# Kernel optimization log

Measured on AMD Instinct MI355X. Metric: run time of the kernel, lower is better.

The kernel has to match this reference:

```python
import jax, jax.numpy as jnp
from jax import lax
import numpy as np

D_MODEL = 2048
BATCH = 2
SEQ = 4096
DEPTH = 1

CTX_LEN = 256
GRID_W = 64
D_MIX = D_MODEL
D_LRU = D_MIX // 2
LRU_BLOCKS = 8
LRU_BS = D_LRU // LRU_BLOCKS
CONV_W = 4
LRU_C = 8.0
D_MV = D_MIX - D_LRU
M_HEADS = 8
M_DV = D_MV // M_HEADS
M_DK = M_DV // 2
D_MQK = M_HEADS * M_DK
CHUNK = 128
D_FF = ((8 * D_MODEL // 3 + 255) // 256) * 256
N_MOD = 9
EPS = 1e-6
HALF = 0.5
IN_WIDTHS = (D_LRU, D_LRU, D_MQK, D_MQK, D_MV, D_MV, 4 * M_HEADS)
D_IN = sum(IN_WIDTHS)
SPLITS = [int(s) for s in np.cumsum(IN_WIDTHS)[:-1]]


def rmsnorm(x, g):
    xf = x.astype(jnp.float32)
    y = xf * lax.rsqrt(jnp.mean(xf * xf, axis=-1, keepdims=True) + EPS)
    return (y * g.astype(jnp.float32)).astype(x.dtype)


def modulate(h, shift, scale):
    return h * (1 + scale) + shift


def swiglu(h, w_up, w_down):
    gate, up = jnp.split(h @ w_up, 2, axis=-1)
    return (jax.nn.silu(gate) * up) @ w_down


def centred_conv(x, w, b):
    T = x.shape[1]
    lo = CONV_W // 2
    xp = jnp.pad(x, ((0, 0), (lo, CONV_W - 1 - lo), (0, 0)))
    return b + sum(xp[:, k:k + T] * w[k] for k in range(CONV_W))


def linear_scan(a, bx, h0):
    bx = bx.at[:, 0].add(a[:, 0] * h0)

    def combine(l, r):
        al, bl = l
        ar, br = r
        return al * ar, ar * bl + br

    _, h = lax.associative_scan(combine, (a, bx), axis=1)
    return h


def rglru_dir(xc, w_r, b_r, w_i, b_i, lam, h0):
    B, T, _ = xc.shape
    xb = xc.reshape(B, T, LRU_BLOCKS, LRU_BS)
    r = jax.nn.sigmoid(jnp.einsum('btnc,ncd->btnd', xb, w_r).reshape(B, T, D_LRU) + b_r)
    i = jax.nn.sigmoid(jnp.einsum('btnc,ncd->btnd', xb, w_i).reshape(B, T, D_LRU) + b_i)
    log_a = -LRU_C * r * jax.nn.softplus(-lam.astype(jnp.float32))
    a = jnp.exp(log_a)
    mult = jnp.sqrt(-jnp.expm1(2.0 * log_a))
    return linear_scan(a, mult * i * xc, h0)


def rglru_bidir(u_lat, u_ctx, conv_w, conv_b, w_r, b_r, w_i, b_i, lam):
    f32 = jnp.float32
    xl = centred_conv(u_lat.astype(f32), conv_w, conv_b)
    xc = centred_conv(u_ctx.astype(f32), conv_w, conv_b)
    z = jnp.zeros((xc.shape[0], D_LRU), f32)

    def run(d, seq, h0):
        return rglru_dir(seq, w_r[d], b_r[d], w_i[d], b_i[d], lam[d], h0)

    hc_f = run(0, xc, z)
    hl_f = run(0, xl, hc_f[:, -1])
    hc_b = run(1, xc[:, ::-1], z)
    hl_b = run(1, xl[:, ::-1], hc_b[:, -1])
    return hl_f + hl_b[:, ::-1], hc_f + hc_b[:, ::-1]


def mlstm_dir(q, k, v, ig, fg, state0):
    B, H, T, DK = q.shape
    DV = v.shape[-1]
    nc = T // CHUNK

    def chunks(t):
        t = t.reshape((B, H, nc, CHUNK) + t.shape[3:])
        return jnp.moveaxis(t, 2, 0)

    log_f = jax.nn.log_sigmoid(fg)
    lower = jnp.tril(jnp.ones((CHUNK, CHUNK), dtype=bool))

    def step(state, xs):
        C, n, m = state
        qc, kc, vc, ic, lfc = xs
        bcum = jnp.cumsum(lfc, axis=-1)
        dmat = bcum[..., :, None] - bcum[..., None, :] + ic[..., None, :]
        dmat = jnp.where(lower, dmat, -jnp.inf)
        inter = bcum + m[..., None]
        m_row = jnp.maximum(inter, jnp.max(dmat, axis=-1))
        w = jnp.einsum('bhtk,bhsk->bhts', qc, kc) * jnp.exp(dmat - m_row[..., None])
        s_inter = jnp.exp(inter - m_row)
        num = s_inter[..., None] * jnp.einsum('bhvk,bhtk->bhtv', C, qc) + jnp.einsum('bhts,bhsv->bhtv', w, vc)
        den = s_inter * jnp.einsum('bhk,bhtk->bht', n, qc) + jnp.sum(w, axis=-1)
        h = num / jnp.maximum(jnp.abs(den), jnp.exp(-m_row))[..., None]
        b_last = bcum[..., -1]
        g = b_last[..., None] - bcum + ic
        m_new = jnp.maximum(b_last + m, jnp.max(g, axis=-1))
        decay = jnp.exp(b_last + m - m_new)
        wg = jnp.exp(g - m_new[..., None])
        C_new = decay[..., None, None] * C + jnp.einsum('bhs,bhsv,bhsk->bhvk', wg, vc, kc)
        n_new = decay[..., None] * n + jnp.einsum('bhs,bhsk->bhk', wg, kc)
        return (C_new, n_new, m_new), h

    state, hs = lax.scan(step, state0, (chunks(q), chunks(k), chunks(v), chunks(ig), chunks(log_f)))
    h = jnp.moveaxis(hs, 0, 2).reshape(B, H, T, DV)
    return h, state


def mlstm_prep(q, k, v, gt):
    f32 = jnp.float32
    B, T, _ = q.shape

    def heads(t, d):
        return t.astype(f32).reshape(B, T, M_HEADS, d).transpose(0, 2, 1, 3)

    gates = gt.astype(f32).reshape(B, T, 4, M_HEADS).transpose(2, 0, 3, 1)
    return heads(q, M_DK), heads(k, M_DK) * (M_DK ** -0.5), heads(v, M_DV), gates


def mlstm_bidir(lat, ctx_in):
    ql, kl, vl, gl = lat
    qc, kc, vc, gc = ctx_in
    B = qc.shape[0]
    f32 = jnp.float32
    zero = (jnp.zeros((B, M_HEADS, M_DV, M_DK), f32), jnp.zeros((B, M_HEADS, M_DK), f32),
            jnp.zeros((B, M_HEADS), f32))

    def fl(t):
        return jnp.flip(t, axis=2)

    hc_f, st_f = mlstm_dir(qc, kc, vc, gc[0], gc[1], zero)
    hl_f, _ = mlstm_dir(ql, kl, vl, gl[0], gl[1], st_f)
    hc_b, st_b = mlstm_dir(fl(qc), fl(kc), fl(vc), jnp.flip(gc[2], -1), jnp.flip(gc[3], -1), zero)
    hl_b, _ = mlstm_dir(fl(ql), fl(kl), fl(vl), jnp.flip(gl[2], -1), jnp.flip(gl[3], -1), st_b)
    return hl_f + fl(hl_b), hc_f + fl(hc_b)


def mlstm_headnorm(hh, gain):
    B, H, T, DV = hh.shape
    hh = hh * lax.rsqrt(jnp.mean(hh * hh, axis=-1, keepdims=True) + EPS)
    return hh.transpose(0, 2, 1, 3).reshape(B, T, H * DV) * gain.astype(jnp.float32)


def to_colmajor(t, rows):
    B, T, F = t.shape
    return t.reshape(B, rows, GRID_W, F).transpose(0, 2, 1, 3).reshape(B, T, F)


def from_colmajor(t, rows):
    B, T, F = t.shape
    return t.reshape(B, GRID_W, rows, F).transpose(0, 2, 1, 3).reshape(B, T, F)


def token_mix(h, hc, rows, is_last, w_in, b_mgate, lru_conv_w, lru_conv_b, lru_w_r, lru_b_r,
              lru_w_i, lru_b_i, lru_lam, mlstm_norm, w_out):
    lx, lg, q, k, v, o, gt = jnp.split(h @ w_in, SPLITS, axis=-1)
    lxc, lgc, qc, kc, vc, oc, gtc = jnp.split(hc @ w_in, SPLITS, axis=-1)
    f32 = jnp.float32
    rl, rc = rglru_bidir(lx, lxc, lru_conv_w, lru_conv_b, lru_w_r, lru_b_r, lru_w_i, lru_b_i, lru_lam)
    lru_lat = jax.nn.gelu(lg.astype(f32)) * rl
    cm = lambda t: to_colmajor(t, rows)
    ml, mc = mlstm_bidir(mlstm_prep(cm(q), cm(k), cm(v), cm(gt) + b_mgate),
                         mlstm_prep(qc, kc, vc, gtc + b_mgate))
    mls_lat = from_colmajor(mlstm_headnorm(ml, mlstm_norm), rows) * jax.nn.sigmoid(o.astype(f32))
    y = jnp.concatenate([lru_lat, mls_lat], axis=-1).astype(h.dtype) @ w_out
    if is_last:
        return y, None
    lru_c = jax.nn.gelu(lgc.astype(f32)) * rc
    mls_c = mlstm_headnorm(mc, mlstm_norm) * jax.nn.sigmoid(oc.astype(f32))
    yc = jnp.concatenate([lru_c, mls_c], axis=-1).astype(hc.dtype) @ w_out
    return y, yc


def layer(x, ctx, mod, mod_c, rows, is_last, ffn1_norm, ffn1_w_up, ffn1_w_down, mix_norm, w_in,
          b_mgate, lru_conv_w, lru_conv_b, lru_w_r, lru_b_r, lru_w_i, lru_b_i, lru_lam, mlstm_norm,
          w_out, ffn2_norm, ffn2_w_up, ffn2_w_down):
    sh1, sc1, g1, sh2, sc2, g2, sh3, sc3, g3 = jnp.split(mod, N_MOD, axis=-1)
    csh1, csc1, cg1, csh2, csc2, cg2, csh3, csc3, cg3 = jnp.split(mod_c, N_MOD, axis=-1)
    x = x + HALF * g1 * swiglu(modulate(rmsnorm(x, ffn1_norm), sh1, sc1), ffn1_w_up, ffn1_w_down)
    ctx = ctx + HALF * cg1 * swiglu(modulate(rmsnorm(ctx, ffn1_norm), csh1, csc1), ffn1_w_up, ffn1_w_down)
    h = modulate(rmsnorm(x, mix_norm), sh2, sc2)
    hc = modulate(rmsnorm(ctx, mix_norm), csh2, csc2)
    y, yc = token_mix(h, hc, rows, is_last, w_in, b_mgate, lru_conv_w, lru_conv_b, lru_w_r, lru_b_r,
                      lru_w_i, lru_b_i, lru_lam, mlstm_norm, w_out)
    x = x + g2 * y
    x = x + HALF * g3 * swiglu(modulate(rmsnorm(x, ffn2_norm), sh3, sc3), ffn2_w_up, ffn2_w_down)
    if not is_last:
        ctx = ctx + cg2 * yc
        ctx = ctx + HALF * cg3 * swiglu(modulate(rmsnorm(ctx, ffn2_norm), csh3, csc3), ffn2_w_up, ffn2_w_down)
    return x, ctx


def setup_inputs(seed: int = 0) -> dict:
    key = jax.random.key(seed)
    ks = jax.random.split(key, 32)
    f32 = jnp.float32

    def nrm(k, shape, s):
        return jax.random.normal(k, shape, f32) * s

    x = nrm(ks[0], (BATCH, SEQ, D_MODEL), 1.0)
    c = nrm(ks[1], (BATCH, D_MODEL), 1.0)
    ctx = nrm(ks[2], (BATCH, CTX_LEN, D_MODEL), 1.0)
    c_ctx = nrm(ks[3], (D_MODEL,), 1.0)
    ada_w = nrm(ks[4], (DEPTH, D_MODEL, N_MOD * D_MODEL), 0.5 * D_MODEL ** -0.5)
    ada_b = nrm(ks[5], (DEPTH, N_MOD * D_MODEL), 0.01)
    ffn1_norm = 1.0 + nrm(ks[6], (DEPTH, D_MODEL), 0.01)
    ffn1_w_up = nrm(ks[7], (DEPTH, D_MODEL, 2 * D_FF), D_MODEL ** -0.5)
    ffn1_w_down = nrm(ks[8], (DEPTH, D_FF, D_MODEL), D_FF ** -0.5)
    mix_norm = 1.0 + nrm(ks[9], (DEPTH, D_MODEL), 0.01)
    w_in = nrm(ks[10], (DEPTH, D_MODEL, D_IN), D_MODEL ** -0.5)
    f_off = jnp.stack([jnp.zeros((M_HEADS,), f32), jnp.linspace(3.0, 6.0, M_HEADS, dtype=f32)])
    b_mgate = (nrm(ks[11], (DEPTH, 2, 2, M_HEADS), 0.1) + f_off).reshape(DEPTH, 4 * M_HEADS)
    lru_conv_w = nrm(ks[12], (DEPTH, CONV_W, D_LRU), CONV_W ** -0.5)
    lru_conv_b = nrm(ks[13], (DEPTH, D_LRU), 0.01)
    lru_w_r = nrm(ks[14], (DEPTH, 2, LRU_BLOCKS, LRU_BS, LRU_BS), LRU_BS ** -0.5)
    lru_b_r = nrm(ks[15], (DEPTH, 2, D_LRU), 0.01)
    lru_w_i = nrm(ks[16], (DEPTH, 2, LRU_BLOCKS, LRU_BS, LRU_BS), LRU_BS ** -0.5)
    lru_b_i = nrm(ks[17], (DEPTH, 2, D_LRU), 0.01)
    a0 = jax.random.uniform(ks[18], (DEPTH, 2, D_LRU), f32, minval=0.9, maxval=0.999)
    lru_lam = jnp.log(a0) - jnp.log1p(-a0)
    mlstm_norm = 1.0 + nrm(ks[19], (DEPTH, D_MV), 0.01)
    w_out = nrm(ks[20], (DEPTH, D_MIX, D_MODEL), D_MIX ** -0.5)
    ffn2_norm = 1.0 + nrm(ks[21], (DEPTH, D_MODEL), 0.01)
    ffn2_w_up = nrm(ks[22], (DEPTH, D_MODEL, 2 * D_FF), D_MODEL ** -0.5)
# ... rest of the reference not shown
```

## Files before the change

### kernel.hip

```cpp
#include <hip/hip_runtime.h>
#include <hip/hip_cooperative_groups.h>
#include <cstdio>
#include <cstdint>
namespace cg = cooperative_groups;
#define STAGE 99
#define PROBE 0
namespace pg8 {
#define PG8_LAS __attribute__((address_space(3)))
typedef unsigned short bf16_t;
typedef short bf16x8 __attribute__((ext_vector_type(8)));
typedef float f32x4 __attribute__((ext_vector_type(4)));
typedef unsigned u32x4 __attribute__((ext_vector_type(4)));
constexpr int BM = 256, BK = 64, HALF = 128, HTB = HALF * BK * 2  , STAGE_BYTES = 8 * HTB, NXCD = 8, WGM = 8;

__host__ __device__ __forceinline__ int lds_byte(int r, int c) { const int st = (r >> 4) * 2 + (c >> 5), rr = r & 15, cc = c & 31, ob = rr * 64 + cc * 2; return st * 1024 + (ob ^ (((ob >> 9) & 1) << 5)); }
__host__ __device__ __forceinline__ void stage_rc(int b, int& R, int& C) { const int st = b / 1024, sb = b % 1024, swz = sb ^ (((sb >> 9) & 1) << 5); R = (st >> 1) * 16 + swz / 64; C = (st & 1) * 32 + (swz % 64) / 2; }
__host__ __device__ __forceinline__ int perm32(int rho) { const int n = rho >> 4, i = rho & 15; return 8 * (i >> 2) + 4 * n + (i & 3); }

struct Unit { int pm, pn; };
struct Gemm { const bf16_t* A; const bf16_t* Bt; int M, N, K; };

struct StaticOrder {
    int nM, nN, nwg, G, c;
    __host__ __device__ void init(int M, int N, int G_, int c_) { nM = M / BM; nN = N / BM; nwg = nM * nN; G = G_; c = c_; }
    __host__ __device__ bool next(int i, Unit& u) const {
        const long L = (long)i * G + c; if (L >= nwg) return false;
        int wgid = (int)L; { const int q = nwg / NXCD, r = nwg % NXCD, xcd = wgid % NXCD, off = wgid / NXCD; wgid = (xcd < r ? xcd * (q + 1) : r * (q + 1) + (xcd - r) * q) + off; }
        const int nig = WGM * nN, gid = wgid / nig, fm = gid * WGM, gsz = (nM - fm) < WGM ? (nM - fm) : WGM;
        u.pm = fm + ((wgid % nig) % gsz); u.pn = (wgid % nig) / gsz; return true;
    }
    __device__ __forceinline__ void a_ready(const Unit&) const {}
    __device__ __forceinline__ void done(const Unit&) const {}
};

__device__ __forceinline__ unsigned cvt_pk_bf16(float lo, float hi) { unsigned r; asm volatile("v_cvt_pk_bf16_f32 %0, %1, %2" : "=v"(r) : "v"(lo), "v"(hi)); return r; }
typedef float f32x2 __attribute__((ext_vector_type(2)));
__device__ __forceinline__ f32x2 gelu_pk(f32x2 v) {
    const f32x2 av = __builtin_elementwise_abs(v), d = av * 0.2316418882f + 1.0f;
    f32x2 t; t.x = __builtin_amdgcn_rcpf(d.x); t.y = __builtin_amdgcn_rcpf(d.y);
    f32x2 q = t * 0.5307027145f + (-0.7265760135f); q = q * t + 0.7107068705f; q = q * t + (-0.142248368f); q = q * t + 0.127414796f; q = q * t;
    const f32x2 s = (v * v) * (-0.72134752044f);
    f32x2 e; e.x = __builtin_amdgcn_exp2f(s.x); e.y = __builtin_amdgcn_exp2f(s.y);
    const f32x2 m = v * (q * e), r = v - m;
    f32x2 o; o.x = v.x < 0.f ? m.x : r.x; o.y = v.y < 0.f ? m.y : r.y; return o;
}

template <class Epi, class Sched, bool ALIGN_EPI = false, bool SP2 = false>
__device__ __forceinline__ void gemm_phase(PG8_LAS unsigned char* lds, const Gemm g, const Sched& S, const Epi& E) {
    const int tid = threadIdx.x, wid = __builtin_amdgcn_readfirstlane(tid >> 6), lane = tid & 63, wr = wid >> 2, wc = wid & 3, fr = lane & 15, fq = lane >> 4;
    const int K = g.K, nt = K / BK;
    unsigned voffA[2], voffB[2];
#pragma unroll
    for (int i = 0; i < 2; ++i) { int R, C; stage_rc(tid * 16 + i * 8192, R, C); const int Rb = Epi::PERM ? ((R & ~31) + perm32(R & 31)) : R;
        voffA[i] = (unsigned)(R * K + C) * 2u; voffB[i] = (unsigned)(Rb * K + C) * 2u; }
    const size_t kstep = (size_t)(BK * 2);
    const size_t hstep = (size_t)HALF * K * 2;
    const size_t tstep = 2 * hstep;
    const unsigned ldsw = (unsigned)wid * 1024u;
    const int aoff = lds_byte(wr * 64 + fr, fq * 8), boff = lds_byte(wc * 32 + fr, fq * 8);
#define PG8_SA(b, h) (((b) * 2 + (h)) * HTB)
#define PG8_SB(b, h) ((4 + (b) * 2 + (h)) * HTB)
#define PG8_STAGE(bufoff, gbase, voff) do { _Pragma("unroll") for (int _i = 0; _i < 2; ++_i) \
        __builtin_amdgcn_global_load_lds((const unsigned*)((const char*)(gbase) + (voff)[_i]), (PG8_LAS unsigned*)(lds + (bufoff) + ldsw + _i * 8192), 16, 0, 0); } while (0)
#define PG8_LDA(dst, b, h) do { _Pragma("unroll") for (int m = 0; m < 4; ++m) _Pragma("unroll") for (int k = 0; k < 2; ++k) dst[m][k] = *(const PG8_LAS bf16x8*)(lds + PG8_SA(b, h) + aoff + m * 2048 + k * 1024); } while (0)
#define PG8_LDB(dst, b, h) do { _Pragma("unroll") for (int n = 0; n < 2; ++n) _Pragma("unroll") for (int k = 0; k < 2; ++k) dst[n][k] = *(const PG8_LAS bf16x8*)(lds + PG8_SB(b, h) + boff + n * 2048 + k * 1024); } while (0)
#define PG8_MMA(ai, bj, At, Bt) do { __builtin_amdgcn_s_setprio(1); _Pragma("unroll") for (int m = 0; m < 4; ++m) _Pragma("unroll") for (int n = 0; n < 2; ++n) _Pragma("unroll") for (int k = 0; k < 2; ++k) \
        acc[ai][bj][m][n] = __builtin_amdgcn_mfma_f32_16x16x32_bf16(Bt[n][k], At[m][k], acc[ai][bj][m][n], 0, 0, 0); __builtin_amdgcn_s_setprio(0); } while (0)
#define PG8_WAIT_V(n) asm volatile("s_waitcnt vmcnt(" #n ")" ::: "memory")
#define PG8_WAIT_L(n) asm volatile("s_waitcnt lgkmcnt(" #n ")" ::: "memory")
#define PG8_BAR __builtin_amdgcn_s_barrier()
#define PG8_SCHED __builtin_amdgcn_sched_barrier(0)
    Unit cur, nxt; int ui = 0;
    if (!S.next(0, cur)) return;
    f32x4 acc[2][2][4][2];
#pragma unroll
    for (int a = 0; a < 2; ++a)
#pragma unroll
        for (int b = 0; b < 2; ++b)
#pragma unroll
            for (int m = 0; m < 4; ++m)
#pragma unroll
                for (int n = 0; n < 2; ++n) acc[a][b][m][n] = (f32x4){0.f, 0.f, 0.f, 0.f};
    bf16x8 At[4][2], B0[2][2], B1[2][2];
    const char* cA = (const char*)g.A + (size_t)cur.pm * tstep; const char* cB = (const char*)g.Bt + (size_t)cur.pn * tstep;
    S.a_ready(cur);
    if constexpr (SP2) {
        PG8_STAGE(PG8_SB(0, 0), cB, voffB); PG8_STAGE(PG8_SB(0, 1), cB + hstep, voffB); PG8_STAGE(PG8_SA(0, 0), cA, voffA); PG8_STAGE(PG8_SA(0, 1), cA + hstep, voffA);
        if (wr == 1) PG8_BAR;
        PG8_WAIT_V(2); PG8_BAR;
        PG8_STAGE(PG8_SB(1, 0), cB + kstep, voffB); PG8_STAGE(PG8_SA(1, 0), cA + kstep, voffA); PG8_STAGE(PG8_SB(1, 1), cB + hstep + kstep, voffB);
        PG8_WAIT_V(6); PG8_BAR;
    } else {
        PG8_STAGE(PG8_SB(0, 0), cB, voffB); PG8_STAGE(PG8_SA(0, 0), cA, voffA); PG8_STAGE(PG8_SB(0, 1), cB + hstep, voffB); PG8_STAGE(PG8_SA(0, 1), cA + hstep, voffA);
        if (wr == 1) PG8_BAR;
        PG8_WAIT_V(4); PG8_BAR;
        PG8_STAGE(PG8_SB(1, 0), cB + kstep, voffB); PG8_STAGE(PG8_SA(1, 0), cA + kstep, voffA); PG8_STAGE(PG8_SB(1, 1), cB + hstep + kstep, voffB);
        PG8_WAIT_V(6); PG8_BAR;
    }
    for (;;) {
        const bool has_next = S.next(ui + 1, nxt);
        const char* nA = has_next ? (const char*)g.A + (size_t)nxt.pm * tstep : cA; const char* nB = has_next ? (const char*)g.Bt + (size_t)nxt.pn * tstep : cB;
        for (int t = 0; t < nt; t += 2) {
            const bool last = (t == nt - 2);
            const char* a1 = cA + (size_t)(t + 1) * kstep;
            const char* a2 = last ? nA : cA + (size_t)(t + 2) * kstep; const char* b2 = last ? nB : cB + (size_t)(t + 2) * kstep;
            const char* a3 = a2 + kstep; const char* b3 = b2 + kstep;
            if (last && has_next) S.a_ready(nxt);
            if constexpr (SP2) {
            PG8_LDB(B0, 0, 0); PG8_LDB(B1, 0, 1); PG8_SCHED; PG8_LDA(At, 0, 0); PG8_STAGE(PG8_SA(1, 1), a1 + hstep, voffA);
            PG8_WAIT_V(8); PG8_WAIT_L(0); PG8_BAR; PG8_MMA(0, 0, At, B0); PG8_MMA(0, 1, At, B1); PG8_BAR; PG8_SCHED;
            PG8_LDA(At, 0, 1); PG8_STAGE(PG8_SB(0, 0), b2, voffB); PG8_STAGE(PG8_SB(0, 1), b2 + hstep, voffB); PG8_STAGE(PG8_SA(0, 0), a2, voffA);
            PG8_WAIT_V(8); PG8_WAIT_L(0); PG8_BAR; PG8_MMA(1, 0, At, B0); PG8_MMA(1, 1, At, B1); PG8_BAR; PG8_SCHED;
            PG8_LDB(B0, 1, 0); PG8_LDB(B1, 1, 1); PG8_SCHED; PG8_LDA(At, 1, 0); PG8_STAGE(PG8_SA(0, 1), a2 + hstep, voffA);
            PG8_WAIT_V(8); PG8_WAIT_L(0); PG8_BAR; PG8_MMA(0, 0, At, B0); PG8_MMA(0, 1, At, B1); PG8_BAR; PG8_SCHED;
            PG8_LDA(At, 1, 1); PG8_STAGE(PG8_SB(1, 0), b3, voffB); PG8_STAGE(PG8_SB(1, 1), b3 + hstep, voffB); PG8_STAGE(PG8_SA(1, 0), a3, voffA);
            PG8_WAIT_V(8); PG8_WAIT_L(0); PG8_BAR; PG8_MMA(1, 0, At, B0); PG8_MMA(1, 1, At, B1); PG8_BAR; PG8_SCHED;
            } else {
            PG8_LDB(B0, 0, 0); PG8_SCHED; PG8_LDA(At, 0, 0); PG8_STAGE(PG8_SA(1, 1), a1 + hstep, voffA);
            PG8_WAIT_L(8); PG8_BAR; PG8_WAIT_L(0); PG8_MMA(0, 0, At, B0); PG8_BAR; PG8_SCHED;
            PG8_LDB(B1, 0, 1); PG8_STAGE(PG8_SB(0, 0), b2, voffB);
            PG8_BAR; PG8_WAIT_L(0); PG8_MMA(0, 1, At, B1); PG8_BAR;
            PG8_LDA(At, 0, 1); PG8_STAGE(PG8_SA(0, 0), a2, voffA);
            PG8_BAR; PG8_WAIT_L(0); PG8_MMA(1, 0, At, B0); PG8_BAR; PG8_SCHED;
            PG8_STAGE(PG8_SB(0, 1), b2 + hstep, voffB);
            PG8_WAIT_V(6); PG8_BAR; PG8_MMA(1, 1, At, B1); PG8_BAR;
            PG8_LDB(B0, 1, 0); PG8_SCHED; PG8_LDA(At, 1, 0); PG8_STAGE(PG8_SA(0, 1), a2 + hstep, voffA);
            PG8_WAIT_L(8); PG8_BAR; PG8_WAIT_L(0); PG8_MMA(0, 0, At, B0); PG8_BAR; PG8_SCHED;
            PG8_LDB(B1, 1, 1); PG8_STAGE(PG8_SB(1, 0), b3, voffB);
            PG8_BAR; PG8_WAIT_L(0); PG8_MMA(0, 1, At, B1); PG8_BAR;
            PG8_LDA(At, 1, 1); PG8_STAGE(PG8_SA(1, 0), a3, voffA);
            PG8_BAR; PG8_WAIT_L(0); PG8_MMA(1, 0, At, B0); PG8_BAR; PG8_SCHED;
            PG8_STAGE(PG8_SB(1, 1), b3 + hstep, voffB);
            PG8_WAIT_V(6); PG8_BAR; PG8_MMA(1, 1, At, B1); PG8_BAR;
            }
        }
        if constexpr (ALIGN_EPI) { if (wr == 0) PG8_BAR; }
        if constexpr (!Epi::AFTER_DRAIN) { E(acc, cur, wr, wc, fr, fq); S.done(cur); }
        if (!has_next) break;
#pragma unroll
        for (int a = 0; a < 2; ++a)
#pragma unroll
            for (int b = 0; b < 2; ++b)
#pragma unroll
                for (int m = 0; m < 4; ++m)
#pragma unroll
                    for (int n = 0; n < 2; ++n) acc[a][b][m][n] = (f32x4){0.f, 0.f, 0.f, 0.f};
        cur = nxt; cA = nA; cB = nB; ++ui;
        if constexpr (ALIGN_EPI) { if (wr == 1) PG8_BAR; }
    }
    PG8_WAIT_V(0);
    if constexpr (!ALIGN_EPI) { if (wr == 0) PG8_BAR; }
    PG8_BAR;
    if constexpr (Epi::AFTER_DRAIN) { E.fused(acc, cur, wr, wc, fr, fq, lds, wid, lane); S.done(cur); }
#undef PG8_SA
// ... 99 lines not shown
__device__ __forceinline__ float bfhi(unsigned w) { return __uint_as_float(w & 0xffff0000u); }
__device__ __forceinline__ float bf2f(unsigned short h) { return __uint_as_float((unsigned)h << 16); }
__device__ __forceinline__ float sigmoidf_(float x) { return 1.0f / (1.0f + __expf(-x)); }
__device__ __forceinline__ float siluf_(float x) { return x / (1.0f + __expf(-x)); }
__device__ __forceinline__ float logsigmoidf_(float x) { return fminf(x, 0.f) - log1pf(__expf(-fabsf(x))); }
__device__ __forceinline__ float gelu_tanhf_(float x) { const float u = 0.7978845608028654f * (x + 0.044715f * x * x * x); return 0.5f * x * (1.0f + tanhf(u)); }
__device__ __forceinline__ float wave_sum(float v) {
#pragma unroll
    for (int o = 1; o < 64; o <<= 1) v += __shfl_xor(v, o);
    return v;
}
__device__ __forceinline__ float wave_max(float v) {
#pragma unroll
    for (int o = 1; o < 64; o <<= 1) v = fmaxf(v, __shfl_xor(v, o));
    return v;
}
__device__ __forceinline__ float wave_incl_sum(float v, int lane) {
#pragma unroll
    for (int o = 1; o < 64; o <<= 1) { const float t = __shfl_up(v, o); if (lane >= o) v += t; }
    return v;
}
__device__ __forceinline__ float wave_incl_max(float v, int lane) {
#pragma unroll
    for (int o = 1; o < 64; o <<= 1) { const float t = __shfl_up(v, o); if (lane >= o) v = fmaxf(v, t); }
    return v;
}
__device__ __forceinline__ bf16x8 pack8(const float* p) {
    const f32x4 a = *(const f32x4*)p, b = *(const f32x4*)(p + 4);
    u32x4 w; w.x = pk2(a.x, a.y); w.y = pk2(a.z, a.w); w.z = pk2(b.x, b.y); w.w = pk2(b.z, b.w);
    return __builtin_bit_cast(bf16x8, w);
}
#define MFMA16(a, b, c) __builtin_amdgcn_mfma_f32_16x16x32_bf16((a), (b), (c), 0, 0, 0)

struct EpiSwiglu {
    static constexpr bool PERM = true, AFTER_DRAIN = false;
    bf16_t* O; int ldc;
    __device__ __forceinline__ void operator()(const f32x4 (&acc)[2][2][4][2], const pg8::Unit& u, int wr, int wc, int fr, int fq) const {
        const int row0 = u.pm * 256 + wr * 64 + fr, col0 = u.pn * 128 + wc * 32 + 8 * fq;
#pragma unroll
        for (int ai = 0; ai < 2; ++ai)
#pragma unroll
            for (int m = 0; m < 4; ++m) {
                bf16_t* rowp = O + (size_t)(row0 + ai * 128 + m * 16) * ldc + col0;
                const f32x4 g0 = acc[ai][0][m][0], g1 = acc[ai][0][m][1], u0 = acc[ai][1][m][0], u1 = acc[ai][1][m][1];
                u32x4 w;
                w.x = pk2(siluf_(g0[0]) * u0[0], siluf_(g0[1]) * u0[1]); w.y = pk2(siluf_(g0[2]) * u0[2], siluf_(g0[3]) * u0[3]);
                w.z = pk2(siluf_(g1[0]) * u1[0], siluf_(g1[1]) * u1[1]); w.w = pk2(siluf_(g1[2]) * u1[2], siluf_(g1[3]) * u1[3]);
                *(u32x4*)rowp = w;
            }
    }
};
struct EpiResid {
    static constexpr bool PERM = false, AFTER_DRAIN = false;
    const float* baseL; const float* baseC; float* out; const float* mod; int goff; float scale;
    __device__ __forceinline__ void operator()(const f32x4 (&acc)[2][2][4][2], const pg8::Unit& u, int wr, int wc, int fr, int fq) const {
        const int rowt = u.pm * 256; const int mr = rowt < ML ? (rowt >> 12) : 2;
        const float* bp = rowt < ML ? baseL : baseC - (size_t)ML * D;
        const float* gp = mod + (size_t)mr * NMOD + goff;
        const int col0 = u.pn * 256 + wc * 32 + 4 * fq;
#pragma unroll
        for (int bj = 0; bj < 2; ++bj)
#pragma unroll
            for (int n = 0; n < 2; ++n) {
                const int c = col0 + bj * 128 + n * 16;
                const f32x4 gv = *(const f32x4*)(gp + c) * scale;
#pragma unroll
                for (int ai = 0; ai < 2; ++ai)
#pragma unroll
                    for (int m = 0; m < 4; ++m) {
                        const size_t off = (size_t)(rowt + ai * 128 + wr * 64 + m * 16 + fr) * D + c;
                        const f32x4 bs = *(const f32x4*)(bp + off);
                        *(f32x4*)(out + off) = bs + gv * acc[ai][bj][m][n];
                    }
                asm volatile("" ::: "memory");
            }
    }
};
struct EpiInProj {
    static constexpr bool PERM = true, AFTER_DRAIN = false;
    bf16_t* P; float* G; const float* bm;
    __device__ __forceinline__ void operator()(const f32x4 (&acc)[2][2][4][2], const pg8::Unit& u, int wr, int wc, int fr, int fq) const {
        const int row0 = u.pm * 256 + wr * 64 + fr, col0 = u.pn * 256 + wc * 32 + 8 * fq;
        const bool gates = (u.pn == PC_GT / 256) && (wc == 0);
#pragma unroll
        for (int ai = 0; ai < 2; ++ai)
#pragma unroll
            for (int m = 0; m < 4; ++m) {
                const int row = row0 + ai * 128 + m * 16;
                bf16_t* rowp = P + (size_t)row * DINP + col0;
#pragma unroll
                for (int bj = 0; bj < 2; ++bj) {
                    const f32x4 v0 = acc[ai][bj][m][0], v1 = acc[ai][bj][m][1];
                    u32x4 w; w.x = pk2(v0[0], v0[1]); w.y = pk2(v0[2], v0[3]); w.z = pk2(v1[0], v1[1]); w.w = pk2(v1[2], v1[3]);
                    *(u32x4*)(rowp + bj * 128) = w;
                }
                if (gates) {
                    const f32x4 b0 = *(const f32x4*)(bm + 8 * fq), b1 = *(const f32x4*)(bm + 8 * fq + 4);
                    *(f32x4*)(G + (size_t)row * 32 + 8 * fq) = acc[ai][0][m][0] + b0;
                    *(f32x4*)(G + (size_t)row * 32 + 8 * fq + 4) = acc[ai][0][m][1] + b1;
                }
            }
    }
};

__device__ __forceinline__ void transpose_item(const float* __restrict__ W, int K, int N, bf16_t* __restrict__ WT, int k0, int n0, int drow0, float* scr, int lane) {
#pragma unroll 8
    for (int i = 0; i < 32; ++i) { const int kk = 2 * i + (lane >> 5); scr[kk * 33 + (lane & 31)] = W[(size_t)(k0 + kk) * N + n0 + (lane & 31)]; }
    __builtin_amdgcn_s_waitcnt(0); asm volatile("" ::: "memory");
    const int c = lane & 7;
#pragma unroll
    for (int j = 0; j < 4; ++j) { const int n = (lane >> 3) + 8 * j; const float* s = scr + (8 * c) * 33 + n;
        u32x4 o; o.x = pk2(s[0 * 33], s[1 * 33]); o.y = pk2(s[2 * 33], s[3 * 33]); o.z = pk2(s[4 * 33], s[5 * 33]); o.w = pk2(s[6 * 33], s[7 * 33]);
        *(u32x4*)(WT + (size_t)(drow0 + n) * K + k0 + 8 * c) = o; }
    __builtin_amdgcn_s_waitcnt(0); asm volatile("" ::: "memory");
}
__device__ __forceinline__ int swiglu_row(int n0) {
    return n0 < DFF ? 256 * (n0 >> 7) + (n0 & 127) : 256 * ((n0 - DFF) >> 7) + 128 + ((n0 - DFF) & 127);
}
constexpr int T_UP = 32 * 352, T_DN = 88 * 64, T_IN = 32 * 161, T_OUT = 32 * 64, T_G = 256;
constexpr int T_ALL = 2 * T_UP + 2 * T_DN + T_IN + T_OUT + T_G;
__device__ __forceinline__ void p0_item(const Args& a, int it, float* scr, int lane) {
    unsigned char* ws = a.ws;
    if (it < 2 * T_UP) { const int w = it >= T_UP; const int r = it - w * T_UP; const int kb = r / 352, nb = r % 352;
        transpose_item(a.in[w ? 22 : 7], D, 2 * DFF, (bf16_t*)(ws + (w ? WS_WUP2 : WS_WUP1)), 64 * kb, 32 * nb, swiglu_row(32 * nb), scr, lane); return; }
    it -= 2 * T_UP;
    if (it < 2 * T_DN) { const int w = it >= T_DN; const int r = it - w * T_DN; const int kb = r / 64, nb = r % 64;
        transpose_item(a.in[w ? 23 : 8], DFF, D, (bf16_t*)(ws + (w ? WS_WDN2 : WS_WDN1)), 64 * kb, 32 * nb, 32 * nb, scr, lane); return; }
    it -= 2 * T_DN;
    if (it < T_IN) { const int kb = it / 161, nb = it % 161; transpose_item(a.in[10], D, DIN, (bf16_t*)(ws + WS_WIN), 64 * kb, 32 * nb, 32 * nb, scr, lane); return; }
    it -= T_IN;
    if (it < T_OUT) { const int kb = it / 64, nb = it % 64; transpose_item(a.in[20], D, D, (bf16_t*)(ws + WS_WOUT), 64 * kb, 32 * nb, 32 * nb, scr, lane); return; }
    it -= T_OUT;
    { const int mi = it >> 3, sub = it & 7, g = mi >> 4, d = (mi >> 3) & 1, n = mi & 7;
      transpose_item(a.in[g ? 16 : 14] + (size_t)(d * 8 + n) * 16384, 128, 128, (bf16_t*)(ws + WS_WG) + (size_t)((n * 2 + d) * 2 + g) * 16384, 64 * (sub >> 2), 32 * (sub & 3), 32 * (sub & 3), scr, lane); }
}
__device__ __forceinline__ void phase0(const Args& a, unsigned char* lds, int tid, int lane, int wave) {
    const int G = gridDim.x, bx = blockIdx.x;
    float* sc = (float*)lds;
    float* red = (float*)(lds + 24576);
    float* mod = (float*)(a.ws + WS_MOD);
    if (bx < 144) {
        for (int i = tid; i < 3 * D; i += NTHR) { const int r = i >> 11, k = i & 2047; const float c = r < 2 ? a.in[1][r * D + k] : a.in[3][k]; sc[i] = siluf_(c); }
        __syncthreads();
        for (int it = bx; it < 144; it += G) {
            const float* w = a.in[4] + (size_t)(wave * 256) * NMOD + it * 128 + 2 * lane;
            float a00 = 0.f, a01 = 0.f, a10 = 0.f, a11 = 0.f, a20 = 0.f, a21 = 0.f;
#pragma unroll 8
            for (int k = 0; k < 256; ++k) {
                const float2 wv = *(const float2*)(w + (size_t)k * NMOD);
                const float s0 = sc[wave * 256 + k], s1 = sc[D + wave * 256 + k], s2 = sc[2 * D + wave * 256 + k];
                a00 += s0 * wv.x; a01 += s0 * wv.y; a10 += s1 * wv.x; a11 += s1 * wv.y; a20 += s2 * wv.x; a21 += s2 * wv.y;
            }
            red[(wave * 6 + 0) * 64 + lane] = a00; red[(wave * 6 + 1) * 64 + lane] = a01; red[(wave * 6 + 2) * 64 + lane] = a10;
            red[(wave * 6 + 3) * 64 + lane] = a11; red[(wave * 6 + 4) * 64 + lane] = a20; red[(wave * 6 + 5) * 64 + lane] = a21;
            __syncthreads();
            if (tid < 384) { const int r = tid >> 7, cc = tid & 127; float s = a.in[5][it * 128 + cc];
#pragma unroll
                for (int w8 = 0; w8 < 8; ++w8) s += red[(w8 * 6 + r * 2 + (cc & 1)) * 64 + (cc >> 1)];
                mod[(size_t)r * NMOD + it * 128 + cc] = s; }
            __syncthreads();
        }
    }
    __syncthreads();
    { u32x4* z = (u32x4*)((bf16_t*)(a.ws + WS_WIN) + (size_t)DIN * D); const int nz = (DINP - DIN) * D / 8;
      for (int i = bx * NTHR + tid; i < nz; i += G * NTHR) z[i] = (u32x4){0u, 0u, 0u, 0u}; }
    float* scr = (float*)(lds + wave * 16384);
    if (G == 256) {
        const int start = bx < 144 ? 106 * bx : 144 * 106 + 232 * (bx - 144), cnt = bx < 144 ? 106 : 232;
        for (int i = wave; i < cnt; i += 8) p0_item(a, start + i, scr, lane);
    } else {
        for (int it = bx * 8 + wave; it < T_ALL; it += G * 8) p0_item(a, it, scr, lane);
    }
}
static_assert(144 * 106 + 112 * 232 == T_ALL, "phase-0 split");

__device__ __forceinline__ void norm_mod_rows(const float* srcL, const float* srcC, int nrows, const float* gnorm, const float* mod, int sub, bf16_t* XN, int gw, int NGW, int lane) {
    for (int m = gw; m < nrows; m += NGW) {
        const float* xr = m < ML ? srcL + (size_t)m * D : srcC + (size_t)(m - ML) * D;
        const int mr = m < ML ? (m >> 12) : 2;
        const float* sh = mod + (size_t)mr * NMOD + (3 * sub) * D; const float* scl = sh + D;
        f32x4 v[8]; float s = 0.f;
#pragma unroll
        for (int j = 0; j < 8; ++j) { v[j] = ((const f32x4*)xr)[lane + 64 * j]; s += (v[j].x * v[j].x + v[j].y * v[j].y) + (v[j].z * v[j].z + v[j].w * v[j].w); }
        const float r = 1.0f / sqrtf(wave_sum(s) * (1.0f / D) + EPS);
        unsigned long long* o8 = (unsigned long long*)(XN + (size_t)m * D) + lane;
#pragma unroll
        for (int j = 0; j < 8; ++j) {
            const f32x4 g = ((const f32x4*)gnorm)[lane + 64 * j], shv = ((const f32x4*)sh)[lane + 64 * j], scv = ((const f32x4*)scl)[lane + 64 * j];
            const f32x4 y = (v[j] * r * g) * (scv + 1.0f) + shv;
            o8[64 * j] = (unsigned long long)pk2(y.x, y.y) | ((unsigned long long)pk2(y.z, y.w) << 32);
        }
    }
}
__device__ __forceinline__ void final_norm_rows(const float* X, const float* gnorm, float* out, int gw, int NGW, int lane) {
    for (int m = gw; m < ML; m += NGW) {
        const f32x4* xr = (const f32x4*)(X + (size_t)m * D) + lane;
        f32x4 v[8]; float s = 0.f;
#pragma unroll
        for (int j = 0; j < 8; ++j) { v[j] = xr[64 * j]; s += (v[j].x * v[j].x + v[j].y * v[j].y) + (v[j].z * v[j].z + v[j].w * v[j].w); }
        const float r = 1.0f / sqrtf(wave_sum(s) * (1.0f / D) + EPS);
        f32x4* o = (f32x4*)(out + (size_t)m * D) + lane;
#pragma unroll
        for (int j = 0; j < 8; ++j) { const f32x4 g = ((const f32x4*)gnorm)[lane + 64 * j]; o[64 * j] = v[j] * r * g; }
    }
}

__device__ __forceinline__ void lru_local_item(unsigned char* lds, int item, const Args& a, int tid, int lane, int wave) {
    const bf16_t* P = (const bf16_t*)(a.ws + WS_ACT);
    const bf16_t* WG = (const bf16_t*)(a.ws + WS_WG);
    bf16_t* HL = (bf16_t*)(a.ws + WS_HL); bf16_t* AC = (bf16_t*)(a.ws + WS_AC);
    float* CSUM = (float*)(a.ws + WS_CSUM);
    float* XC = (float*)lds;
    float* LA = (float*)(lds + 33792);
    float* LB = (float*)(lds + 67584);
    float* SEG = (float*)(lds + 101376);
    const int n = item & 7, sc = item >> 3;
    int b, ck, rowbase, seqlen, chunkidx; bool islat;
    if (sc < 128) { b = sc >> 6; ck = sc & 63; rowbase = b * SEQ; seqlen = SEQ; islat = true; chunkidx = 4 + ck; }
    else { const int s2 = sc - 128; b = s2 >> 2; ck = s2 & 3; rowbase = ML + b * CTXL; seqlen = CTXL; islat = false; chunkidx = ck; }
    const int t0 = ck * 64;
    {
        const int tok = tid >> 3, c8 = tid & 7, ch0 = n * 128 + c8 * 16;
        float accv[16];
#pragma unroll
        for (int i = 0; i < 16; i += 4) { const f32x4 bb = *(const f32x4*)(a.in[13] + ch0 + i); accv[i] = bb.x; accv[i + 1] = bb.y; accv[i + 2] = bb.z; accv[i + 3] = bb.w; }
#pragma unroll
        for (int k = 0; k < 4; ++k) {
            const int t = t0 + tok + k - 2;
            if (t >= 0 && t < seqlen) {
                const u32x4* src = (const u32x4*)(P + (size_t)(rowbase + t) * DINP + PC_LX + ch0);
                const u32x4 x0 = src[0], x1 = src[1];
                const float* cw = a.in[12] + k * 1024 + ch0;
                const unsigned xw[8] = {x0.x, x0.y, x0.z, x0.w, x1.x, x1.y, x1.z, x1.w};
#pragma unroll
                for (int i = 0; i < 8; ++i) { accv[2 * i] += cw[2 * i] * bflo(xw[i]); accv[2 * i + 1] += cw[2 * i + 1] * bfhi(xw[i]); }
            }
// ... 306 lines not shown
    const float* gain = a.in[19] + h * 128;
#pragma unroll
    for (int i = 0; i < 4; ++i) {
        float ss = 0.f;
#pragma unroll
        for (int nt = 0; nt < 8; ++nt) ss += hsum[nt][i] * hsum[nt][i];
        ss += __shfl_xor(ss, 1); ss += __shfl_xor(ss, 2); ss += __shfl_xor(ss, 4); ss += __shfl_xor(ss, 8);
        const float rinv = 1.0f / sqrtf(ss * (1.0f / 128.0f) + EPS);
        const size_t row = (size_t)mrow_lat(b, c * 128 + trow + i);
#pragma unroll
        for (int nt = 0; nt < 8; ++nt) { const int v = 16 * nt + fr;
            const float o = bf2f(P[row * DINP + PC_O + h * 128 + v]);
            YA[row * D + 1024 + h * 128 + v] = f2bf(hsum[nt][i] * rinv * gain[v] * sigmoidf_(o)); }
    }
    __syncthreads();
}

#ifndef PROBE
#define PROBE 0
#endif
#ifndef STAGE
#define STAGE 99
#endif
__global__ void __launch_bounds__(NTHR, 2) mega(Args a) {
    extern __shared__ __attribute__((aligned(16))) unsigned char lds[];
    cg::grid_group grid = cg::this_grid();
    const int tid = threadIdx.x, lane = tid & 63, wave = __builtin_amdgcn_readfirstlane(tid >> 6);
    const int G = gridDim.x, gw = blockIdx.x * 8 + wave, NGW = G * 8;
    unsigned char* ws = a.ws;
    float* mod = (float*)(ws + WS_MOD);
    bf16_t* XN = (bf16_t*)(ws + WS_XN);
    bf16_t* ACT = (bf16_t*)(ws + WS_ACT);
    bf16_t* P = (bf16_t*)(ws + WS_ACT);
    float* X = (float*)(ws + WS_X);
    PG8_LAS unsigned char* ldsl = (PG8_LAS unsigned char*)lds;
    volatile LAS unsigned* MISC = (volatile LAS unsigned*)(ldsl + (LDS_BYTES - 64));
    if (tid < 16) MISC[tid] = 0u;
    __syncthreads();
    const XcdBarrier xbar = xcd_barrier_post((unsigned*)(ws + WS_BAR), MISC + 8);
    if (a.never) grid.sync();
#define GSYNC() xcd_barrier(xbar)

    phase0(a, lds, tid, lane, wave);
    GSYNC();
#if PROBE == 6
    for (int i = 0; i < 10; ++i) GSYNC();
#endif
#if PROBE == 1
    phase0(a, lds, tid, lane, wave);
    GSYNC();
#endif
    norm_mod_rows(a.in[0], a.in[2], MT, a.in[6], mod, 0, XN, gw, NGW, lane);
    GSYNC();
    { pg8::Gemm g{XN, (const bf16_t*)(ws + WS_WUP1), MT, 2 * DFF, D}; pg8::StaticOrder S; S.init(MT, 2 * DFF, G, (int)blockIdx.x);
      EpiSwiglu E{ACT, DFF}; pg8::gemm_phase<EpiSwiglu, pg8::StaticOrder, true, true>(ldsl, g, S, E); }
    GSYNC();
#if PROBE == 2
    { pg8::Gemm g{XN, (const bf16_t*)(ws + WS_WUP1), MT, 2 * DFF, D}; pg8::StaticOrder S; S.init(MT, 2 * DFF, G, (int)blockIdx.x);
      EpiSwiglu E{ACT, DFF}; pg8::gemm_phase<EpiSwiglu, pg8::StaticOrder, true, true>(ldsl, g, S, E); }
    GSYNC();
#endif
    { pg8::Gemm g{ACT, (const bf16_t*)(ws + WS_WDN1), MT, D, DFF}; pg8::StaticOrder S; S.init(MT, D, G, (int)blockIdx.x);
      EpiResid E{a.in[0], a.in[2], X, mod, 2 * D, 0.5f}; pg8::gemm_phase<EpiResid, pg8::StaticOrder, true, true>(ldsl, g, S, E); }
    GSYNC();
#if STAGE >= 2
    norm_mod_rows(X, X + (size_t)ML * D, MT, a.in[9], mod, 1, XN, gw, NGW, lane);
    GSYNC();
    { pg8::Gemm g{XN, (const bf16_t*)(ws + WS_WIN), MT, DINP, D}; pg8::StaticOrder S; S.init(MT, DINP, G, (int)blockIdx.x);
      EpiInProj E{P, (float*)(ws + WS_G), a.in[11]}; pg8::gemm_phase<EpiInProj, pg8::StaticOrder, true, true>(ldsl, g, S, E); }
    GSYNC();
    for (int it = blockIdx.x; it < 1088 + 544; it += G) {
        if (it < 1088) lru_local_item(lds, it, a, tid, lane, wave);
        else mlstm_local_item(lds, it - 1088, a, tid, lane, wave);
    }
    GSYNC();
    lru_carry(a, blockIdx.x * NTHR + tid, G * NTHR);
    mlstm_state_scan(a, blockIdx.x * NTHR + tid, G * NTHR);
    GSYNC();
    for (int it = blockIdx.x; it < 512; it += G) mlstm_out_item(lds, it, a, tid, lane, wave);
    lru_combine_rows(a, gw, NGW, lane);
    GSYNC();
#if PROBE == 3
    for (int it = blockIdx.x; it < 1088 + 544; it += G) {
        if (it < 1088) lru_local_item(lds, it, a, tid, lane, wave);
        else mlstm_local_item(lds, it - 1088, a, tid, lane, wave);
    }
    GSYNC();
#endif
#if PROBE == 4
    lru_carry(a, blockIdx.x * NTHR + tid, G * NTHR);
    mlstm_state_scan(a, blockIdx.x * NTHR + tid, G * NTHR);
    GSYNC();
#endif
#if PROBE == 5
    for (int it = blockIdx.x; it < 512; it += G) mlstm_out_item(lds, it, a, tid, lane, wave);
    lru_combine_rows(a, gw, NGW, lane);
    GSYNC();
#endif
    { pg8::Gemm g{(const bf16_t*)(ws + WS_YA), (const bf16_t*)(ws + WS_WOUT), ML, D, D}; pg8::StaticOrder S; S.init(ML, D, G, (int)blockIdx.x);
      EpiResid E{X, X, X, mod, 5 * D, 1.0f}; pg8::gemm_phase<EpiResid, pg8::StaticOrder, true, true>(ldsl, g, S, E); }
    GSYNC();
#endif
#if STAGE >= 3
    norm_mod_rows(X, X, ML, a.in[21], mod, 2, XN, gw, NGW, lane);
    GSYNC();
    { pg8::Gemm g{XN, (const bf16_t*)(ws + WS_WUP2), ML, 2 * DFF, D}; pg8::StaticOrder S; S.init(ML, 2 * DFF, G, (int)blockIdx.x);
      EpiSwiglu E{ACT, DFF}; pg8::gemm_phase<EpiSwiglu, pg8::StaticOrder, true, true>(ldsl, g, S, E); }
    GSYNC();
    { pg8::Gemm g{ACT, (const bf16_t*)(ws + WS_WDN2), ML, D, DFF}; pg8::StaticOrder S; S.init(ML, D, G, (int)blockIdx.x);
      EpiResid E{X, X, X, mod, 8 * D, 0.5f}; pg8::gemm_phase<EpiResid, pg8::StaticOrder, true, true>(ldsl, g, S, E); }
    GSYNC();
#endif
    final_norm_rows(X, a.in[24], a.out, gw, NGW, lane);
}

extern "C" void kernel_launch(void* const* d_in, const int* in_sizes, int n_in, void* d_out, int out_size, void* d_ws, size_t ws_size, hipStream_t stream) {
    static int grid = 0;
    if (grid == 0) {
        if (n_in != 25 || out_size != ML * D || ws_size < WS_END) { fprintf(stderr, "kernel_launch: unexpected shapes (n_in %d out %d ws %zu)\n", n_in, out_size, ws_size); grid = -1; return; }
        int dev = 0, cus = 0, per_cu = 0;
        hipGetDevice(&dev);
        hipDeviceGetAttribute(&cus, hipDeviceAttributeMultiprocessorCount, dev);
        hipFuncSetAttribute((const void*)mega, hipFuncAttributeMaxDynamicSharedMemorySize, LDS_BYTES);
        hipOccupancyMaxActiveBlocksPerMultiprocessor(&per_cu, (const void*)mega, NTHR, LDS_BYTES);
        if (per_cu < 1) fprintf(stderr, "kernel_launch: occupancy query says %d blocks per CU\n", per_cu);
        (void)hipGetLastError();
        grid = cus;
    }
    if (grid < 0) return;
    if (hipMemsetAsync((char*)d_ws + WS_BAR, 0, 16384, stream) != hipSuccess) { fprintf(stderr, "kernel_launch: memset of the barrier words failed\n"); return; }
    Args a{};
    for (int i = 0; i < 25; ++i) a.in[i] = (const float*)d_in[i];
    a.out = (float*)d_out; a.ws = (unsigned char*)d_ws;
    void* args[] = {&a};
    hipError_t e = hipLaunchCooperativeKernel((const void*)mega, dim3(grid), dim3(NTHR), args, LDS_BYTES, stream);
    if (e != hipSuccess) fprintf(stderr, "cooperative launch failed: %s (grid %d)\n", hipGetErrorString(e), grid);
}
```

Before: 1.795 ms.

## Split-K the context rows of the first FFN down-projection to fill idle CUs

```diff
diff --git a/kernel.hip b/kernel.hip
--- a/kernel.hip
+++ b/kernel.hip
@@ -17,8 +17,8 @@
 __host__ __device__ __forceinline__ void stage_rc(int b, int& R, int& C) { const int st = b / 1024, sb = b % 1024, swz = sb ^ (((sb >> 9) & 1) << 5); R = (st >> 1) * 16 + swz / 64; C = (st & 1) * 32 + (swz % 64) / 2; }
 __host__ __device__ __forceinline__ int perm32(int rho) { const int n = rho >> 4, i = rho & 15; return 8 * (i >> 2) + 4 * n + (i & 3); }
 
-struct Unit { int pm, pn; };
-struct Gemm { const bf16_t* A; const bf16_t* Bt; int M, N, K; };
+struct Unit { int pm, pn, k0; };
+struct Gemm { const bf16_t* A; const bf16_t* Bt; int M, N, K, ld; };
 
 struct StaticOrder {
     int nM, nN, nwg, G, c;
@@ -27,7 +27,7 @@
         const long L = (long)i * G + c; if (L >= nwg) return false;
         int wgid = (int)L; { const int q = nwg / NXCD, r = nwg % NXCD, xcd = wgid % NXCD, off = wgid / NXCD; wgid = (xcd < r ? xcd * (q + 1) : r * (q + 1) + (xcd - r) * q) + off; }
         const int nig = WGM * nN, gid = wgid / nig, fm = gid * WGM, gsz = (nM - fm) < WGM ? (nM - fm) : WGM;
-        u.pm = fm + ((wgid % nig) % gsz); u.pn = (wgid % nig) / gsz; return true;
+        u.pm = fm + ((wgid % nig) % gsz); u.pn = (wgid % nig) / gsz; u.k0 = 0; return true;
     }
     __device__ __forceinline__ void a_ready(const Unit&) const {}
     __device__ __forceinline__ void done(const Unit&) const {}
@@ -48,7 +48,7 @@
 template <class Epi, class Sched, bool ALIGN_EPI = false, bool SP2 = false>
 __device__ __forceinline__ void gemm_phase(PG8_LAS unsigned char* lds, const Gemm g, const Sched& S, const Epi& E) {
     const int tid = threadIdx.x, wid = __builtin_amdgcn_readfirstlane(tid >> 6), lane = tid & 63, wr = wid >> 2, wc = wid & 3, fr = lane & 15, fq = lane >> 4;
-    const int K = g.K, nt = K / BK;
+    const int K = g.ld, nt = g.K / BK;
     unsigned voffA[2], voffB[2];
 #pragma unroll
     for (int i = 0; i < 2; ++i) { int R, C; stage_rc(tid * 16 + i * 8192, R, C); const int Rb = Epi::PERM ? ((R & ~31) + perm32(R & 31)) : R;
@@ -82,7 +82,7 @@
 #pragma unroll
                 for (int n = 0; n < 2; ++n) acc[a][b][m][n] = (f32x4){0.f, 0.f, 0.f, 0.f};
     bf16x8 At[4][2], B0[2][2], B1[2][2];
-    const char* cA = (const char*)g.A + (size_t)cur.pm * tstep; const char* cB = (const char*)g.Bt + (size_t)cur.pn * tstep;
+    const char* cA = (const char*)g.A + (size_t)cur.pm * tstep + (size_t)cur.k0 * 2; const char* cB = (const char*)g.Bt + (size_t)cur.pn * tstep + (size_t)cur.k0 * 2;
     S.a_ready(cur);
     if constexpr (SP2) {
         PG8_STAGE(PG8_SB(0, 0), cB, voffB); PG8_STAGE(PG8_SB(0, 1), cB + hstep, voffB); PG8_STAGE(PG8_SA(0, 0), cA, voffA); PG8_STAGE(PG8_SA(0, 1), cA + hstep, voffA);
@@ -99,7 +99,7 @@
     }
     for (;;) {
         const bool has_next = S.next(ui + 1, nxt);
-        const char* nA = has_next ? (const char*)g.A + (size_t)nxt.pm * tstep : cA; const char* nB = has_next ? (const char*)g.Bt + (size_t)nxt.pn * tstep : cB;
+        const char* nA = has_next ? (const char*)g.A + (size_t)nxt.pm * tstep + (size_t)nxt.k0 * 2 : cA; const char* nB = has_next ? (const char*)g.Bt + (size_t)nxt.pn * tstep + (size_t)nxt.k0 * 2 : cB;
         for (int t = 0; t < nt; t += 2) {
             const bool last = (t == nt - 2);
             const char* a1 = cA + (size_t)(t + 1) * kstep;
@@ -305,25 +305,29 @@
 };
 struct EpiResid {
     static constexpr bool PERM = false, AFTER_DRAIN = false;
-    const float* baseL; const float* baseC; float* out; const float* mod; int goff; float scale;
+    const float* baseL; const float* baseC; float* out; const float* mod; int goff; float scale; float* part;
     __device__ __forceinline__ void operator()(const f32x4 (&acc)[2][2][4][2], const pg8::Unit& u, int wr, int wc, int fr, int fq) const {
         const int rowt = u.pm * 256; const int mr = rowt < ML ? (rowt >> 12) : 2;
         const float* bp = rowt < ML ? baseL : baseC - (size_t)ML * D;
         const float* gp = mod + (size_t)mr * NMOD + goff;
         const int col0 = u.pn * 256 + wc * 32 + 4 * fq;
+        const bool isp = part != nullptr;
+        float* op = isp ? part + (size_t)(u.k0 >> 9) * ((size_t)MC * D) - (size_t)ML * D : out;
 #pragma unroll
         for (int bj = 0; bj < 2; ++bj)
 #pragma unroll
             for (int n = 0; n < 2; ++n) {
                 const int c = col0 + bj * 128 + n * 16;
-                const f32x4 gv = *(const f32x4*)(gp + c) * scale;
+                f32x4 gv = *(const f32x4*)(gp + c) * scale;
+                if (isp) gv = (f32x4){1.f, 1.f, 1.f, 1.f};
 #pragma unroll
                 for (int ai = 0; ai < 2; ++ai)
 #pragma unroll
                     for (int m = 0; m < 4; ++m) {
                         const size_t off = (size_t)(rowt + ai * 128 + wr * 64 + m * 16 + fr) * D + c;
-                        const f32x4 bs = *(const f32x4*)(bp + off);
-                        *(f32x4*)(out + off) = bs + gv * acc[ai][bj][m][n];
+                        f32x4 bs = {0.f, 0.f, 0.f, 0.f};
+                        if (!isp) bs = *(const f32x4*)(bp + off);
+                        *(f32x4*)(op + off) = bs + gv * acc[ai][bj][m][n];
                     }
                 asm volatile("" ::: "memory");
             }
@@ -354,6 +358,33 @@
                 }
             }
     }
+};
+
+struct EpiPartial {
+    static constexpr bool PERM = false, AFTER_DRAIN = false;
+    float* part;
+    __device__ __forceinline__ void operator()(const f32x4 (&acc)[2][2][4][2], const pg8::Unit& u, int wr, int wc, int fr, int fq) const {
+        float* base = part + (size_t)(u.k0 >> 9) * ((size_t)MC * D) + (size_t)(u.pm * 256 - ML) * D;
+        const int col0 = u.pn * 256 + wc * 32 + 4 * fq;
+#pragma unroll
+        for (int bj = 0; bj < 2; ++bj)
+#pragma unroll
+            for (int n = 0; n < 2; ++n) {
+#pragma unroll
+                for (int ai = 0; ai < 2; ++ai)
+#pragma unroll
+                    for (int m = 0; m < 4; ++m) *(f32x4*)(base + (size_t)(ai * 128 + wr * 64 + m * 16 + fr) * D + col0 + bj * 128 + n * 16) = acc[ai][bj][m][n];
+                asm volatile("" ::: "memory");
+            }
+    }
+};
+constexpr int NSPLIT = 11, KSPLIT = DFF / NSPLIT;
+struct SplitOrder {
+    int G, c;
+    __device__ void init(int G_, int c_) { G = G_; c = c_; }
+    __device__ bool next(int i, pg8::Unit& u) const { const int L = i * G + c; if (L >= 16 * NSPLIT) return false; const int sp = L % NSPLIT, t = L / NSPLIT; u.pm = ML / 256 + (t >> 3); u.pn = t & 7; u.k0 = sp * KSPLIT; return true; }
+    __device__ __forceinline__ void a_ready(const pg8::Unit&) const {}
+    __device__ __forceinline__ void done(const pg8::Unit&) const {}
 };
 
 __device__ __forceinline__ void transpose_item(const float* __restrict__ W, int K, int N, bf16_t* __restrict__ WT, int k0, int n0, int drow0, float* scr, int lane) {
@@ -427,14 +458,23 @@
 }
 static_assert(144 * 106 + 112 * 232 == T_ALL, "phase-0 split");
 
-__device__ __forceinline__ void norm_mod_rows(const float* srcL, const float* srcC, int nrows, const float* gnorm, const float* mod, int sub, bf16_t* XN, int gw, int NGW, int lane) {
+__device__ __forceinline__ void norm_mod_rows(const float* srcL, const float* srcC, int nrows, const float* gnorm, const float* mod, int sub, bf16_t* XN, int gw, int NGW, int lane, const float* part = nullptr, const float* pgate = nullptr) {
     for (int m = gw; m < nrows; m += NGW) {
         const float* xr = m < ML ? srcL + (size_t)m * D : srcC + (size_t)(m - ML) * D;
         const int mr = m < ML ? (m >> 12) : 2;
         const float* sh = mod + (size_t)mr * NMOD + (3 * sub) * D; const float* scl = sh + D;
         f32x4 v[8]; float s = 0.f;
 #pragma unroll
-        for (int j = 0; j < 8; ++j) { v[j] = ((const f32x4*)xr)[lane + 64 * j]; s += (v[j].x * v[j].x + v[j].y * v[j].y) + (v[j].z * v[j].z + v[j].w * v[j].w); }
+        for (int j = 0; j < 8; ++j) v[j] = ((const f32x4*)xr)[lane + 64 * j];
+        if (part != nullptr && m >= ML) {
+#pragma unroll
+            for (int j = 0; j < 8; ++j) { f32x4 ps = {0.f, 0.f, 0.f, 0.f};
+#pragma unroll
+                for (int sp = 0; sp < NSPLIT; ++sp) ps += ((const f32x4*)(part + (size_t)sp * ((size_t)MC * D) + (size_t)(m - ML) * D))[lane + 64 * j];
+                v[j] += ((const f32x4*)pgate)[lane + 64 * j] * 0.5f * ps; }
+        }
+#pragma unroll
+        for (int j = 0; j < 8; ++j) s += (v[j].x * v[j].x + v[j].y * v[j].y) + (v[j].z * v[j].z + v[j].w * v[j].w);
         const float r = 1.0f / sqrtf(wave_sum(s) * (1.0f / D) + EPS);
         unsigned long long* o8 = (unsigned long long*)(XN + (size_t)m * D) + lane;
 #pragma unroll
@@ -847,21 +887,23 @@
 #endif
     norm_mod_rows(a.in[0], a.in[2], MT, a.in[6], mod, 0, XN, gw, NGW, lane);
     GSYNC();
-    { pg8::Gemm g{XN, (const bf16_t*)(ws + WS_WUP1), MT, 2 * DFF, D}; pg8::StaticOrder S; S.init(MT, 2 * DFF, G, (int)blockIdx.x);
+    { pg8::Gemm g{XN, (const bf16_t*)(ws + WS_WUP1), MT, 2 * DFF, D, D}; pg8::StaticOrder S; S.init(MT, 2 * DFF, G, (int)blockIdx.x);
       EpiSwiglu E{ACT, DFF}; pg8::gemm_phase<EpiSwiglu, pg8::StaticOrder, true, true>(ldsl, g, S, E); }
     GSYNC();
 #if PROBE == 2
-    { pg8::Gemm g{XN, (const bf16_t*)(ws + WS_WUP1), MT, 2 * DFF, D}; pg8::StaticOrder S; S.init(MT, 2 * DFF, G, (int)blockIdx.x);
+    { pg8::Gemm g{XN, (const bf16_t*)(ws + WS_WUP1), MT, 2 * DFF, D, D}; pg8::StaticOrder S; S.init(MT, 2 * DFF, G, (int)blockIdx.x);
       EpiSwiglu E{ACT, DFF}; pg8::gemm_phase<EpiSwiglu, pg8::StaticOrder, true, true>(ldsl, g, S, E); }
     GSYNC();
 #endif
-    { pg8::Gemm g{ACT, (const bf16_t*)(ws + WS_WDN1), MT, D, DFF}; pg8::StaticOrder S; S.init(MT, D, G, (int)blockIdx.x);
-      EpiResid E{a.in[0], a.in[2], X, mod, 2 * D, 0.5f}; pg8::gemm_phase<EpiResid, pg8::StaticOrder, true, true>(ldsl, g, S, E); }
+    { pg8::Gemm g{ACT, (const bf16_t*)(ws + WS_WDN1), ML, D, DFF, DFF}; pg8::StaticOrder S; S.init(ML, D, G, (int)blockIdx.x);
+      EpiResid E{a.in[0], a.in[2], X, mod, 2 * D, 0.5f, nullptr}; pg8::gemm_phase<EpiResid, pg8::StaticOrder, true, true>(ldsl, g, S, E); }
+    { pg8::Gemm g{ACT, (const bf16_t*)(ws + WS_WDN1), MT, D, KSPLIT, DFF}; SplitOrder S; S.init(G, (int)blockIdx.x);
+      EpiResid E{a.in[0], a.in[2], X, mod, 2 * D, 0.5f, (float*)(ws + WS_HL)}; pg8::gemm_phase<EpiResid, SplitOrder, true, true>(ldsl, g, S, E); }
     GSYNC();
 #if STAGE >= 2
-    norm_mod_rows(X, X + (size_t)ML * D, MT, a.in[9], mod, 1, XN, gw, NGW, lane);
-    GSYNC();
-    { pg8::Gemm g{XN, (const bf16_t*)(ws + WS_WIN), MT, DINP, D}; pg8::StaticOrder S; S.init(MT, DINP, G, (int)blockIdx.x);
+    norm_mod_rows(X, a.in[2], MT, a.in[9], mod, 1, XN, gw, NGW, lane, (const float*)(ws + WS_HL), mod + (size_t)2 * NMOD + 2 * D);
+    GSYNC();
+    { pg8::Gemm g{XN, (const bf16_t*)(ws + WS_WIN), MT, DINP, D, D}; pg8::StaticOrder S; S.init(MT, DINP, G, (int)blockIdx.x);
       EpiInProj E{P, (float*)(ws + WS_G), a.in[11]}; pg8::gemm_phase<EpiInProj, pg8::StaticOrder, true, true>(ldsl, g, S, E); }
     GSYNC();
     for (int it = blockIdx.x; it < 1088 + 544; it += G) {
@@ -892,18 +934,18 @@
     lru_combine_rows(a, gw, NGW, lane);
     GSYNC();
 #endif
-    { pg8::Gemm g{(const bf16_t*)(ws + WS_YA), (const bf16_t*)(ws + WS_WOUT), ML, D, D}; pg8::StaticOrder S; S.init(ML, D, G, (int)blockIdx.x);
-      EpiResid E{X, X, X, mod, 5 * D, 1.0f}; pg8::gemm_phase<EpiResid, pg8::StaticOrder, true, true>(ldsl, g, S, E); }
+    { pg8::Gemm g{(const bf16_t*)(ws + WS_YA), (const bf16_t*)(ws + WS_WOUT), ML, D, D, D}; pg8::StaticOrder S; S.init(ML, D, G, (int)blockIdx.x);
+      EpiResid E{X, X, X, mod, 5 * D, 1.0f, nullptr}; pg8::gemm_phase<EpiResid, pg8::StaticOrder, true, true>(ldsl, g, S, E); }
     GSYNC();
 #endif
 #if STAGE >= 3
     norm_mod_rows(X, X, ML, a.in[21], mod, 2, XN, gw, NGW, lane);
     GSYNC();
-    { pg8::Gemm g{XN, (const bf16_t*)(ws + WS_WUP2), ML, 2 * DFF, D}; pg8::StaticOrder S; S.init(ML, 2 * DFF, G, (int)blockIdx.x);
+    { pg8::Gemm g{XN, (const bf16_t*)(ws + WS_WUP2), ML, 2 * DFF, D, D}; pg8::StaticOrder S; S.init(ML, 2 * DFF, G, (int)blockIdx.x);
       EpiSwiglu E{ACT, DFF}; pg8::gemm_phase<EpiSwiglu, pg8::StaticOrder, true, true>(ldsl, g, S, E); }
     GSYNC();
-    { pg8::Gemm g{ACT, (const bf16_t*)(ws + WS_WDN2), ML, D, DFF}; pg8::StaticOrder S; S.init(ML, D, G, (int)blockIdx.x);
-      EpiResid E{X, X, X, mod, 8 * D, 0.5f}; pg8::gemm_phase<EpiResid, pg8::StaticOrder, true, true>(ldsl, g, S, E); }
+    { pg8::Gemm g{ACT, (const bf16_t*)(ws + WS_WDN2), ML, D, DFF, DFF}; pg8::StaticOrder S; S.init(ML, D, G, (int)blockIdx.x);
+      EpiResid E{X, X, X, mod, 8 * D, 0.5f, nullptr}; pg8::gemm_phase<EpiResid, pg8::StaticOrder, true, true>(ldsl, g, S, E); }
     GSYNC();
 #endif
     final_norm_rows(X, a.in[24], a.out, gw, NGW, lane);
```

New measurement: 1.753 ms. 2.3% less time.
